# Performance work log

Hardware: AMD Instinct MI355X
Metric: run time of the kernel (lower is better)

The kernel has to match this reference:

```python
"""Hybrid bidirectional encoder trunk (Hymba-style parallel head groups), post-norm with DeepNorm.

Each layer:
  h      = x @ w_in                      single combined projection, columns split among
                                         [attn q | attn k | attn v | sgu u | sgu v]
  attn   = windowed GQA (|t-s| <= 128) with ALiBi distance penalty and per-head sink logit
  sgu    = chunked spatial gating unit: gelu -> u * (W_s @ LN(v) + b) over 128-position chunks
  x      = LayerNorm(alpha * x + concat(attn, sgu) @ w_o)
  x      = LayerNorm(alpha * x + SwiGLU(x))
Inputs : x_prompt (BATCH, SEQ, D_MODEL), x_sample (DEC_BATCH, DEC_SEQ, D_MODEL), weights stacked over DEPTH.
Outputs: (y_prompt (BATCH, SEQ, D_MODEL), y_sample (DEC_BATCH, DEC_SEQ, D_MODEL)).
"""
import math
import jax, jax.numpy as jnp
from jax import lax
import numpy as np

D_MODEL = 2048
BATCH = 8
SEQ = 2048
DEPTH = 1
DEC_BATCH = 4
DEC_SEQ = 2048

HEAD_DIM = 128
N_HEADS = 8
N_KV_HEADS = 2
ATTN_WIDTH = N_HEADS * HEAD_DIM
KV_WIDTH = N_KV_HEADS * HEAD_DIM
N_SGU_GROUPS = 8
SGU_GROUP_DIM = 128
SGU_WIDTH = N_SGU_GROUPS * SGU_GROUP_DIM
MIX_WIDTH = ATTN_WIDTH + SGU_WIDTH
IN_WIDTH = ATTN_WIDTH + 2 * KV_WIDTH + 2 * SGU_WIDTH
BLOCK = 128
WINDOW = 128
D_FF = int(math.ceil(8 * D_MODEL / 3 / 256) * 256)
LN_EPS = 1e-5
NEG_INF = -1e30
DEEPNORM_ALPHA = (2.0 * DEPTH) ** 0.25
DEEPNORM_BETA = (8.0 * DEPTH) ** -0.25


def _layer_norm(x, g, b):
    xf = x.astype(jnp.float32)
    mu = jnp.mean(xf, axis=-1, keepdims=True)
    xc = xf - mu
    var = jnp.mean(xc * xc, axis=-1, keepdims=True)
    y = xc * lax.rsqrt(var + LN_EPS) * g.astype(jnp.float32) + b.astype(jnp.float32)
    return y.astype(x.dtype)


def _alibi_slopes():
    h = np.arange(1, N_HEADS + 1, dtype=np.float32)
    return jnp.asarray(2.0 ** (-8.0 * h / N_HEADS), dtype=jnp.float32)


def _window_attention(q, k, v, sink):
    B, S, H, D = q.shape
    Hkv = k.shape[2]
    G = H // Hkv
    NC = S // BLOCK
    qb = q.reshape(B, NC, BLOCK, Hkv, G, D)
    pad = ((0, 0), (BLOCK, BLOCK), (0, 0), (0, 0))
    kp = jnp.pad(k, pad).reshape(B, NC + 2, BLOCK, Hkv, D)
    vp = jnp.pad(v, pad).reshape(B, NC + 2, BLOCK, Hkv, D)
    kb = jnp.concatenate([kp[:, :-2], kp[:, 1:-1], kp[:, 2:]], axis=2)
    vb = jnp.concatenate([vp[:, :-2], vp[:, 1:-1], vp[:, 2:]], axis=2)
    scale = 1.0 / math.sqrt(D)
    s = jnp.einsum('bcqhgd,bckhd->bchgqk', qb, kb,
                   preferred_element_type=jnp.float32) * scale
    rel = jnp.arange(3 * BLOCK)[None, :] - BLOCK - jnp.arange(BLOCK)[:, None]
    dist = jnp.abs(rel)
    kpos = jnp.arange(NC)[:, None] * BLOCK - BLOCK + jnp.arange(3 * BLOCK)[None, :]
    valid = (dist <= WINDOW)[None] & ((kpos >= 0) & (kpos < S))[:, None, :]
    slopes = _alibi_slopes().reshape(Hkv, G)
    s = s - slopes[:, :, None, None] * dist.astype(jnp.float32)
    s = jnp.where(valid[None, :, None, None], s, NEG_INF)
    sk = sink.astype(jnp.float32).reshape(Hkv, G)[None, None, :, :, None]
    m = jnp.maximum(jnp.max(s, axis=-1), sk)
    p = jnp.exp(s - m[..., None])
    den = jnp.sum(p, axis=-1) + jnp.exp(sk - m)
    w = (p / den[..., None]).astype(v.dtype)
    o = jnp.einsum('bchgqk,bckhd->bcqhgd', w, vb)
    return o.reshape(B, S, H * D)


def _chunk_sgu(z, ln_g, ln_b, w_s, b_s):
    B, S, _ = z.shape
    NC = S // BLOCK
    u, gv = z[..., :SGU_WIDTH], z[..., SGU_WIDTH:]
    gv = _layer_norm(gv, ln_g, ln_b)
    gv = gv.reshape(B, NC, BLOCK, N_SGU_GROUPS, SGU_GROUP_DIM)
    mixed = jnp.einsum('gts,bcsgd->bctgd', w_s.astype(gv.dtype), gv) + b_s.T[:, :, None].astype(gv.dtype)
    return u * mixed.reshape(B, S, SGU_WIDTH)


def _layer(x, w_in, ln_sgu_g, ln_sgu_b, w_s, b_s, attn_sink, w_o,
           ln1_g, ln1_b, w_gate, w_up, w_down, ln2_g, ln2_b):
    B, S, _ = x.shape
    h = x @ w_in
    o0 = ATTN_WIDTH
    o1 = o0 + KV_WIDTH
    o2 = o1 + KV_WIDTH
    q = h[..., :o0].reshape(B, S, N_HEADS, HEAD_DIM)
    k = h[..., o0:o1].reshape(B, S, N_KV_HEADS, HEAD_DIM)
    v = h[..., o1:o2].reshape(B, S, N_KV_HEADS, HEAD_DIM)
    attn = _window_attention(q, k, v, attn_sink)
    sgu = _chunk_sgu(jax.nn.gelu(h[..., o2:]), ln_sgu_g, ln_sgu_b, w_s, b_s)
    mix = jnp.concatenate([attn, sgu], axis=-1) @ w_o
    x = _layer_norm(DEEPNORM_ALPHA * x + mix, ln1_g, ln1_b)
    ff = (jax.nn.silu(x @ w_gate) * (x @ w_up)) @ w_down
    x = _layer_norm(DEEPNORM_ALPHA * x + ff, ln2_g, ln2_b)
    return x


def setup_inputs(seed: int = 0) -> dict:
    key = jax.random.key(seed)
    ks = jax.random.split(key, 16)
    f32 = jnp.float32
    nrm = lambda k, shape, s: jax.random.normal(k, shape, f32) * s
    return {
        "x_prompt": jax.random.normal(ks[0], (BATCH, SEQ, D_MODEL), f32),
        "x_sample": jax.random.normal(ks[1], (DEC_BATCH, DEC_SEQ, D_MODEL), f32),
        "w_in": nrm(ks[2], (DEPTH, D_MODEL, IN_WIDTH), D_MODEL ** -0.5),
        "ln_sgu_g": 1.0 + nrm(ks[3], (DEPTH, SGU_WIDTH), 0.01),
        "ln_sgu_b": nrm(ks[4], (DEPTH, SGU_WIDTH), 0.01),
        "w_s": nrm(ks[5], (DEPTH, N_SGU_GROUPS, BLOCK, BLOCK), BLOCK ** -0.5),
        "b_s": 1.0 + nrm(ks[6], (DEPTH, N_SGU_GROUPS, BLOCK), 0.01),
        "attn_sink": nrm(ks[7], (DEPTH, N_HEADS), 0.5),
        "w_o": nrm(ks[8], (DEPTH, MIX_WIDTH, D_MODEL), MIX_WIDTH ** -0.5 * DEEPNORM_BETA),
        "ln1_g": 1.0 + nrm(ks[9], (DEPTH, D_MODEL), 0.01),
        "ln1_b": nrm(ks[10], (DEPTH, D_MODEL), 0.01),
        "w_gate": nrm(ks[11], (DEPTH, D_MODEL, D_FF), D_MODEL ** -0.5),
        "w_up": nrm(ks[12], (DEPTH, D_MODEL, D_FF), D_MODEL ** -0.5),
        "w_down": nrm(ks[13], (DEPTH, D_FF, D_MODEL), D_FF ** -0.5 * DEEPNORM_BETA),
        "ln2_g": 1.0 + nrm(ks[14], (DEPTH, D_MODEL), 0.01),
        "ln2_b": nrm(ks[15], (DEPTH, D_MODEL), 0.01),
    }


def reference(x_prompt, x_sample, w_in, ln_sgu_g, ln_sgu_b, w_s, b_s, attn_sink, w_o,
              ln1_g, ln1_b, w_gate, w_up, w_down, ln2_g, ln2_b):
    y_prompt = x_prompt
    y_sample = x_sample
    for l in range(DEPTH):
        p = (w_in[l], ln_sgu_g[l], ln_sgu_b[l], w_s[l], b_s[l], attn_sink[l], w_o[l],
             ln1_g[l], ln1_b[l], w_gate[l], w_up[l], w_down[l], ln2_g[l], ln2_b[l])
        y_prompt = _layer(y_prompt, *p)
        y_sample = _layer(y_sample, *p)
    return (y_prompt, y_sample)
```

## Files before the change

kernel.hip:

```cpp
#include <hip/hip_runtime.h>
#include <hip/hip_cooperative_groups.h>
#include <cstdio>
#include <cstdint>
namespace cg = cooperative_groups;

namespace pg8 {
#define PG8_LAS __attribute__((address_space(3)))
typedef unsigned short bf16_t;
typedef short bf16x8 __attribute__((ext_vector_type(8)));
typedef float f32x4 __attribute__((ext_vector_type(4)));
typedef unsigned u32x4 __attribute__((ext_vector_type(4)));
constexpr int BM = 256, BK = 64, HALF = 128, HTB = HALF * BK * 2  , STAGE_BYTES = 8 * HTB, NXCD = 8, WGM = 8;

__host__ __device__ __forceinline__ int lds_byte(int r, int c) { const int st = (r >> 4) * 2 + (c >> 5), rr = r & 15, cc = c & 31, ob = rr * 64 + cc * 2; return st * 1024 + (ob ^ (((ob >> 9) & 1) << 5)); }
__host__ __device__ __forceinline__ void stage_rc(int b, int& R, int& C) { const int st = b / 1024, sb = b % 1024, swz = sb ^ (((sb >> 9) & 1) << 5); R = (st >> 1) * 16 + swz / 64; C = (st & 1) * 32 + (swz % 64) / 2; }
__host__ __device__ __forceinline__ int perm32(int rho) { const int n = rho >> 4, i = rho & 15; return 8 * (i >> 2) + 4 * n + (i & 3); }

struct Unit { int pm, pn; };
struct Gemm { const bf16_t* A; const bf16_t* Bt; int M, N, K; };

struct StaticOrder {
    int nM, nN, nwg, G, c;
    __host__ __device__ void init(int M, int N, int G_, int c_) { nM = M / BM; nN = N / BM; nwg = nM * nN; G = G_; c = c_; }
    __host__ __device__ bool next(int i, Unit& u) const {
// ... 117 lines not shown
    PG8_BAR;
#undef PG8_SA
#undef PG8_SB
#undef PG8_STAGE
#undef PG8_LDA
#undef PG8_LDB
#undef PG8_MMA
#undef PG8_WAIT_V
#undef PG8_WAIT_L
#undef PG8_BAR
#undef PG8_SCHED
}
}

constexpr int NWAVES = 8, NTHR = 512;
constexpr int M = 24576, MP = 16384, DM = 2048, NIN = 3584, DFF = 5632;
constexpr int COL_K = 1024, COL_V = 1280, COL_U = 1536, COL_GV = 2560;
constexpr int NGC = 192;
constexpr float LN_EPS = 1e-5f;
constexpr float ALPHA = 1.189207115002721f;
constexpr float LOG2E = 1.4426950408889634f;

constexpr size_t MiB = 1u << 20;
constexpr size_t WS_WIN = 1 * MiB, WS_WO = 15 * MiB, WS_W13 = 23 * MiB, WS_W2 = 67 * MiB, WS_ST1 = 89 * MiB;
constexpr size_t WS_XB = 90 * MiB;
constexpr size_t WS_H = 186 * MiB;
constexpr size_t WS_MIX = 354 * MiB;
constexpr size_t WS_HID = 186 * MiB;
constexpr size_t WS_END = 450 * MiB;
static_assert(WS_H + (size_t)M * NIN * 2 == WS_MIX && WS_MIX + (size_t)M * DM * 2 == WS_END && WS_HID + (size_t)M * DFF * 2 == WS_END, "ws map");

constexpr int LDS_BYTES = 131072 + 4096;

#define GAS __attribute__((address_space(1)))
#define LAS __attribute__((address_space(3)))
typedef unsigned short bf16;
typedef unsigned v4u __attribute__((ext_vector_type(4)));
typedef unsigned v2u __attribute__((ext_vector_type(2)));
typedef float f32x4 __attribute__((ext_vector_type(4)));
typedef float f32x2 __attribute__((ext_vector_type(2)));
typedef short bf16x8 __attribute__((ext_vector_type(8)));
using pg8::cvt_pk_bf16;
#define LDS_WAIT() asm volatile("s_waitcnt lgkmcnt(0)" ::: "memory")
__device__ __forceinline__ float bf_lo(unsigned w) { return __uint_as_float(w << 16); }
__device__ __forceinline__ float bf_hi(unsigned w) { return __uint_as_float(w & 0xffff0000u); }
__device__ __forceinline__ float wave_sum(float v) {
#pragma unroll
    for (int o = 1; o < 64; o <<= 1) v += __shfl_xor(v, o);
    return v;
}
__device__ __forceinline__ float gelu_tanh(float x) {
    const float t = x * (-2.3022082f + (-0.10294324f) * x * x);
    return x * __builtin_amdgcn_rcpf(1.0f + __builtin_amdgcn_exp2f(t));
}
__device__ __forceinline__ float silu_f(float x) { return x * __builtin_amdgcn_rcpf(1.0f + __builtin_amdgcn_exp2f(-LOG2E * x)); }

struct EpiH {
    static constexpr bool PERM = true;
    bf16* O;
    __device__ __forceinline__ void operator()(const f32x4 (&acc)[2][2][4][2], const pg8::Unit& u, int wr, int wc, int fr, int fq) const {
        const int row0 = u.pm * 256 + wr * 64 + fr, col0 = u.pn * 256 + wc * 32 + 8 * fq;
        const bool act = u.pn >= 6;
#pragma unroll
        for (int ai = 0; ai < 2; ++ai)
#pragma unroll
            for (int m = 0; m < 4; ++m) { bf16* rowp = O + (size_t)(row0 + ai * 128 + m * 16) * NIN + col0;
#pragma unroll
                for (int bj = 0; bj < 2; ++bj) { f32x4 v0 = acc[ai][bj][m][0], v1 = acc[ai][bj][m][1];
                    if (act) {
#pragma unroll
                        for (int i = 0; i < 4; ++i) { v0[i] = gelu_tanh(v0[i]); v1[i] = gelu_tanh(v1[i]); } }
                    v4u w; w.x = cvt_pk_bf16(v0[0], v0[1]); w.y = cvt_pk_bf16(v0[2], v0[3]); w.z = cvt_pk_bf16(v1[0], v1[1]); w.w = cvt_pk_bf16(v1[2], v1[3]);
                    *(v4u*)(rowp + bj * 128) = w; } }
    }
};
struct EpiY1 {
    static constexpr bool PERM = false;
    const float* xp; const float* xs; float* Y;
    __device__ __forceinline__ void operator()(const f32x4 (&acc)[2][2][4][2], const pg8::Unit& u, int wr, int wc, int fr, int fq) const {
        const int row0 = u.pm * 256 + wr * 64 + fr, col0 = u.pn * 256 + wc * 32 + 4 * fq;
        const float* xb = (u.pm < MP / 256) ? xp : xs - (size_t)MP * DM;
#pragma unroll
        for (int ai = 0; ai < 2; ++ai)
#pragma unroll
            for (int m = 0; m < 4; ++m) { const size_t off = (size_t)(row0 + ai * 128 + m * 16) * DM + col0;
#pragma unroll
                for (int bj = 0; bj < 2; ++bj)
#pragma unroll
                    for (int n = 0; n < 2; ++n) { const f32x4 xv = *(const f32x4*)(xb + off + bj * 128 + n * 16);
                        *(f32x4*)(Y + off + bj * 128 + n * 16) = xv * ALPHA + acc[ai][bj][m][n]; } }
    }
};
struct EpiHid {
    static constexpr bool PERM = true;
    bf16* O;
    __device__ __forceinline__ void operator()(const f32x4 (&acc)[2][2][4][2], const pg8::Unit& u, int wr, int wc, int fr, int fq) const {
// ... 55 lines not shown
    for (int m = gw; m < M; m += NGW) {
        const f32x4* xr = (const f32x4*)(src + (size_t)m * DM) + lane;
        f32x4 v[8]; float s = 0.f;
#pragma unroll
        for (int j = 0; j < 8; ++j) { v[j] = xr[64 * j]; s += (v[j].x + v[j].y) + (v[j].z + v[j].w); }
        const float mean = wave_sum(s) * (1.f / DM); float s2 = 0.f;
#pragma unroll
        for (int j = 0; j < 8; ++j) { v[j] = v[j] - mean; s2 += (v[j].x * v[j].x + v[j].y * v[j].y) + (v[j].z * v[j].z + v[j].w * v[j].w); }
        const float rstd = 1.f / sqrtf(wave_sum(s2) * (1.f / DM) + LN_EPS);
        if (FINAL) {
            f32x4* o = (f32x4*)(dstf + (size_t)m * DM) + lane;
#pragma unroll
            for (int j = 0; j < 8; ++j) o[64 * j] = (v[j] * rstd) * gg[j] + bb[j];
        } else {
            v2u* o = (v2u*)(dstb + (size_t)m * DM) + lane;
#pragma unroll
            for (int j = 0; j < 8; ++j) { const f32x4 y = (v[j] * rstd) * gg[j] + bb[j]; v2u w; w.x = cvt_pk_bf16(y.x, y.y); w.y = cvt_pk_bf16(y.z, y.w); o[64 * j] = w; }
            if (lane == 0) { stats[2 * m] = mean; stats[2 * m + 1] = rstd; }
        }
    }
}

constexpr int VT_PITCH = 784;
__device__ __forceinline__ void attn_unit(LAS unsigned char* lds, const bf16* H, bf16* MIX, const float* sink, int gc, int h, int tid, int wave, int lane) {
    const int c = gc & 15, kv = h >> 2, fr = lane & 15, fq = lane >> 4;
    const int rowq0 = gc * 128, roww0 = rowq0 - 128;
    const bool v0 = (c != 0), v2 = (c != 15);
    __syncthreads();
    {
        const bf16* Kg = H + COL_K + 128 * kv;
#pragma unroll
        for (int it = 0; it < 12; ++it) { const int ch = tid + it * NTHR, row = ch >> 4, cc = ch & 15, kb = row >> 7;
            const int grow = roww0 + row + ((kb == 0 && !v0) ? 128 : 0) - ((kb == 2 && !v2) ? 128 : 0);
            const v4u v = *(const v4u*)(Kg + (size_t)grow * NIN + cc * 8);
            const int g = (((row >> 3) & 3) << 2) | (row & 3);
            *(LAS v4u*)(lds + row * 256 + ((cc ^ g) << 4)) = v; }
    }
    bf16x8 qf[4];
    { const bf16* Qg = H + (size_t)(rowq0 + 16 * wave + fr) * NIN + 128 * h + 8 * fq;
#pragma unroll
      for (int ks = 0; ks < 4; ++ks) qf[ks] = *(const bf16x8*)(Qg + 32 * ks); }
    __syncthreads();
    f32x4 S[24];
#pragma unroll
    for (int j = 0; j < 24; ++j) {
        S[j] = (f32x4){0.f, 0.f, 0.f, 0.f};
        const int krow = 32 * (j >> 1) + 8 * (fr >> 2) + 4 * (j & 1) + (fr & 3);
#pragma unroll
        for (int ks = 0; ks < 4; ++ks) { const bf16x8 kf = *(const LAS bf16x8*)(lds + krow * 256 + (((4 * ks + fq) ^ fr) << 4));
            S[j] = __builtin_amdgcn_mfma_f32_16x16x32_bf16(kf, qf[ks], S[j], 0, 0, 0); }
        if (j & 1) __builtin_amdgcn_sched_barrier(0);
    }
    const float sc2 = 0.08838834764831845f * LOG2E, slope2 = __builtin_amdgcn_exp2f(-(float)(h + 1)) * LOG2E, sink2 = sink[h] * LOG2E;
    const int qi = 16 * wave + fr;
    float mx = sink2;
    const float pen0 = v0 ? 0.f : -1e30f, pen2 = v2 ? 0.f : -1e30f;
    int rel0 = 8 * fq - 128 - qi;
    asm volatile("" : "+v"(rel0));
#pragma unroll
    for (int j = 0; j < 24; ++j) { const int kb = j >> 3; const float pen = kb == 0 ? pen0 : (kb == 2 ? pen2 : 0.f);
#pragma unroll
        for (int i = 0; i < 4; ++i) { const int rel = rel0 + (32 * (j >> 1) + 4 * (j & 1) + i); const int dist = __builtin_abs(rel); const int over = max(dist - 128, 0);
            const float s = (S[j][i] * sc2 - slope2 * (float)dist) - 1e30f * (float)over + pen;
            S[j][i] = s; mx = fmaxf(mx, s); } }
    mx = fmaxf(mx, __shfl_xor(mx, 16)); mx = fmaxf(mx, __shfl_xor(mx, 32));
    float sum = 0.f;
#pragma unroll
    for (int j = 0; j < 24; ++j)
#pragma unroll
        for (int i = 0; i < 4; ++i) { const float p = __builtin_amdgcn_exp2f(S[j][i] - mx); S[j][i] = p; sum += p; }
    sum += __shfl_xor(sum, 16); sum += __shfl_xor(sum, 32);
    const float inv = 1.0f / (sum + __builtin_amdgcn_exp2f(sink2 - mx));
    v4u pf[12];
#pragma unroll
    for (int p = 0; p < 12; ++p) { pf[p].x = cvt_pk_bf16(S[2 * p][0], S[2 * p][1]); pf[p].y = cvt_pk_bf16(S[2 * p][2], S[2 * p][3]);
        pf[p].z = cvt_pk_bf16(S[2 * p + 1][0], S[2 * p + 1][1]); pf[p].w = cvt_pk_bf16(S[2 * p + 1][2], S[2 * p + 1][3]); }
    __syncthreads();
    {
        const bf16* Vg = H + COL_V + 128 * kv;
        for (int blk = tid; blk < 768; blk += NTHR) { const int kb = blk >> 8, r = blk & 255, sblk = r >> 4, dblk = r & 15;
            const int key0 = 128 * kb + 8 * sblk;
            const int grow = roww0 + key0 + ((kb == 0 && !v0) ? 128 : 0) - ((kb == 2 && !v2) ? 128 : 0);
            v4u in[8];
#pragma unroll
            for (int jj = 0; jj < 8; ++jj) in[jj] = *(const v4u*)(Vg + (size_t)(grow + jj) * NIN + 8 * dblk);
#pragma unroll
            for (int i = 0; i < 8; ++i) { v4u o;
#pragma unroll
                for (int t = 0; t < 4; ++t) { const unsigned a = in[2 * t][i >> 1], b = in[2 * t + 1][i >> 1];
                    o[t] = (i & 1) ? ((a >> 16) | (b & 0xffff0000u)) : ((a & 0xffffu) | (b << 16)); }
                *(LAS v4u*)(lds + (8 * dblk + i) * VT_PITCH + key0 * 2) = o; } }
    }
    __syncthreads();
    bf16* Og = MIX + (size_t)(rowq0 + 16 * wave + fr) * DM + 128 * h + 4 * fq;
#pragma unroll
    for (int dt = 0; dt < 8; ++dt) {
        f32x4 o = (f32x4){0.f, 0.f, 0.f, 0.f};
#pragma unroll
        for (int p = 0; p < 12; ++p) {
            const bf16x8 vf = *(const LAS bf16x8*)(lds + (16 * dt + fr) * VT_PITCH + (32 * p + 8 * fq) * 2);
            o = __builtin_amdgcn_mfma_f32_16x16x32_bf16(vf, __builtin_bit_cast(bf16x8, pf[p]), o, 0, 0, 0); }
        v2u w; w.x = cvt_pk_bf16(o[0] * inv, o[1] * inv); w.y = cvt_pk_bf16(o[2] * inv, o[3] * inv);
        *(v2u*)(Og + 16 * dt) = w;
        __builtin_amdgcn_sched_barrier(0);
    }
}

constexpr int GT_PITCH = 272, GT_BYTES = 128 * GT_PITCH;
__device__ __forceinline__ void sgu_unit(LAS unsigned char* lds, const bf16* H, bf16* MIX, const float* lng, const float* lnb, const float* w_s, const float* b_s, int gc, int tid, int wave, int lane) {
    const int r0 = gc * 128, fr = lane & 15, fq = lane >> 4;
    LAS f32x2* ST = (LAS f32x2*)lds;
    LAS unsigned char* GT = lds + 1024;
    __syncthreads();
    {
        const int l16 = lane & 15;
#pragma unroll 1
        for (int it = 0; it < 4; ++it) { const int row = 16 * wave + 4 * it + (lane >> 4);
            const bf16* p = H + (size_t)(r0 + row) * NIN + COL_GV + 8 * l16;
            v4u x[8]; float s = 0.f;
#pragma unroll
            for (int jj = 0; jj < 8; ++jj) { x[jj] = *(const v4u*)(p + 128 * jj);
#pragma unroll
                for (int t = 0; t < 4; ++t) s += bf_lo(x[jj][t]) + bf_hi(x[jj][t]); }
            s += __shfl_xor(s, 1); s += __shfl_xor(s, 2); s += __shfl_xor(s, 4); s += __shfl_xor(s, 8);
            const float mean = s * (1.f / 1024.f); float q = 0.f;
#pragma unroll
            for (int jj = 0; jj < 8; ++jj)
#pragma unroll
                for (int t = 0; t < 4; ++t) { const float a = bf_lo(x[jj][t]) - mean, b = bf_hi(x[jj][t]) - mean; q += a * a + b * b; }
            q += __shfl_xor(q, 1); q += __shfl_xor(q, 2); q += __shfl_xor(q, 4); q += __shfl_xor(q, 8);
            if (l16 == 0) ST[row] = (f32x2){mean, 1.f / sqrtf(q * (1.f / 1024.f) + LN_EPS)}; }
    }
    __syncthreads();
#pragma unroll 1
    for (int gp = 0; gp < 4; ++gp) {
        { const int gsel = tid >> 8, r = tid & 255, sblk = r >> 4, dblk = r & 15, g = 2 * gp + gsel, ch0 = 128 * g + 8 * dblk;
          const f32x4 ga = *(const f32x4*)(lng + ch0), gb = *(const f32x4*)(lng + ch0 + 4), ba = *(const f32x4*)(lnb + ch0), bb = *(const f32x4*)(lnb + ch0 + 4);
          const float gam[8] = {ga.x, ga.y, ga.z, ga.w, gb.x, gb.y, gb.z, gb.w}, bet[8] = {ba.x, ba.y, ba.z, ba.w, bb.x, bb.y, bb.z, bb.w};
          v4u in[8];
#pragma unroll
          for (int jj = 0; jj < 8; ++jj) in[jj] = *(const v4u*)(H + (size_t)(r0 + 8 * sblk + jj) * NIN + COL_GV + ch0);
          f32x2 st[8];
#pragma unroll
          for (int jj = 0; jj < 8; ++jj) st[jj] = ST[8 * sblk + jj];
#pragma unroll
          for (int i = 0; i < 8; ++i) { v4u o;
#pragma unroll
              for (int t = 0; t < 4; ++t) { const unsigned a = in[2 * t][i >> 1], b = in[2 * t + 1][i >> 1];
                  const float xa = (i & 1) ? bf_hi(a) : bf_lo(a), xb = (i & 1) ? bf_hi(b) : bf_lo(b);
                  o[t] = cvt_pk_bf16((xa - st[2 * t].x) * st[2 * t].y * gam[i] + bet[i], (xb - st[2 * t + 1].x) * st[2 * t + 1].y * gam[i] + bet[i]); }
              *(LAS v4u*)(GT + gsel * GT_BYTES + (8 * dblk + i) * GT_PITCH + 16 * sblk) = o; } }
        __syncthreads();
        { const int gsel = wave >> 2, tq = wave & 3, g = 2 * gp + gsel;
          bf16x8 wf[2][4];
#pragma unroll
          for (int tt = 0; tt < 2; ++tt)
#pragma unroll
              for (int ks = 0; ks < 4; ++ks) { const float* wp = w_s + (size_t)(g * 128 + 32 * tq + 16 * tt + fr) * 128 + 32 * ks + 8 * fq;
                  const f32x4 a = *(const f32x4*)wp, b = *(const f32x4*)(wp + 4);
                  v4u w; w.x = cvt_pk_bf16(a.x, a.y); w.y = cvt_pk_bf16(a.z, a.w); w.z = cvt_pk_bf16(b.x, b.y); w.w = cvt_pk_bf16(b.z, b.w);
                  wf[tt][ks] = __builtin_bit_cast(bf16x8, w); }
          const LAS unsigned char* Gb = GT + gsel * GT_BYTES + fr * GT_PITCH + 16 * fq;
#pragma unroll
          for (int dt = 0; dt < 8; ++dt) {
              f32x4 a0 = (f32x4){0.f, 0.f, 0.f, 0.f}, a1 = a0;
#pragma unroll
              for (int ks = 0; ks < 4; ++ks) { const bf16x8 gf = *(const LAS bf16x8*)(Gb + 16 * dt * GT_PITCH + 64 * ks);
                  a0 = __builtin_amdgcn_mfma_f32_16x16x32_bf16(gf, wf[0][ks], a0, 0, 0, 0);
                  a1 = __builtin_amdgcn_mfma_f32_16x16x32_bf16(gf, wf[1][ks], a1, 0, 0, 0); }
#pragma unroll
              for (int tt = 0; tt < 2; ++tt) { const int t = 32 * tq + 16 * tt + fr; const float bias = b_s[g * 128 + t]; const f32x4 a = tt ? a1 : a0;
                  const v2u uu = *(const v2u*)(H + (size_t)(r0 + t) * NIN + COL_U + 128 * g + 16 * dt + 4 * fq);
                  v2u w; w.x = cvt_pk_bf16(bf_lo(uu.x) * (a[0] + bias), bf_hi(uu.x) * (a[1] + bias)); w.y = cvt_pk_bf16(bf_lo(uu.y) * (a[2] + bias), bf_hi(uu.y) * (a[3] + bias));
                  *(v2u*)(MIX + (size_t)(r0 + t) * DM + 1024 + 128 * g + 16 * dt + 4 * fq) = w; }
          } }
        __syncthreads();
    }
}

#ifndef PH_MASK
#define PH_MASK 0xff
#endif
__global__ void __launch_bounds__(NTHR, 2) fwd_megakernel(Args args) {
    extern __shared__ __attribute__((aligned(16))) unsigned char lds_raw[];
    cg::grid_group grid = cg::this_grid();
    LAS unsigned char* lds = (LAS unsigned char*)lds_raw;
    const int tid = threadIdx.x, lane = tid & 63, wave = __builtin_amdgcn_readfirstlane(tid >> 6);
    const int G = gridDim.x, bx = blockIdx.x;
    const int vcu = (G % 8 == 0) ? (bx % 8) * (G / 8) + bx / 8 : bx;
    unsigned char* ws = args.ws;
    const float* xp = args.in[0]; const float* xs = args.in[1];
    const float* w_in = args.in[2]; const float* ln_sgu_g = args.in[3]; const float* ln_sgu_b = args.in[4]; const float* w_s = args.in[5]; const float* b_s = args.in[6];
    const float* sink = args.in[7]; const float* w_o = args.in[8]; const float* ln1_g = args.in[9]; const float* ln1_b = args.in[10];
    const float* w_gate = args.in[11]; const float* w_up = args.in[12]; const float* w_down = args.in[13]; const float* ln2_g = args.in[14]; const float* ln2_b = args.in[15];
    float* out = args.out;
    bf16* WIN_T = (bf16*)(ws + WS_WIN); bf16* WO_T = (bf16*)(ws + WS_WO); bf16* W13_T = (bf16*)(ws + WS_W13); bf16* W2_T = (bf16*)(ws + WS_W2);
    float* ST1 = (float*)(ws + WS_ST1);
    bf16* XB = (bf16*)(ws + WS_XB); bf16* Hb = (bf16*)(ws + WS_H); bf16* MIX = (bf16*)(ws + WS_MIX); bf16* HID = (bf16*)(ws + WS_HID);
    const int gw = vcu * NWAVES + wave, NGW = G * NWAVES;

    if constexpr ((PH_MASK & 1) != 0) {
        LAS float* scr = (LAS float*)(lds + wave * 16384);
        constexpr int I_IN = (DM / 64) * (NIN / 32), I_O = (DM / 64) * (DM / 32), I_G = (DM / 64) * (DFF / 32), I_D = (DFF / 64) * (DM / 32);
        constexpr int NITEMS = I_IN + I_O + 2 * I_G + I_D;
        for (int it = gw; it < NITEMS; it += NGW) {
            int r = it;
            if (r < I_IN) { const int nb = r % (NIN / 32), kb = r / (NIN / 32); p0_transpose_item(w_in, DM, NIN, WIN_T, 32 * nb, 64 * kb, 32 * nb, scr, lane); continue; } r -= I_IN;
            if (r < I_O) { const int nb = r % (DM / 32), kb = r / (DM / 32); p0_transpose_item(w_o, DM, DM, WO_T, 32 * nb, 64 * kb, 32 * nb, scr, lane); continue; } r -= I_O;
            if (r < 2 * I_G) { const int up = r >= I_G ? 1 : 0; if (up) r -= I_G; const int nb = r % (DFF / 32), kb = r / (DFF / 32), n0 = 32 * nb;
                p0_transpose_item(up ? w_up : w_gate, DM, DFF, W13_T, (n0 >> 7) * 256 + up * 128 + (n0 & 127), 64 * kb, n0, scr, lane); continue; } r -= 2 * I_G;
            { const int nb = r % (DM / 32), kb = r / (DM / 32); p0_transpose_item(w_down, DFF, DM, W2_T, 32 * nb, 64 * kb, 32 * nb, scr, lane); }
        }
        const size_t n8 = (size_t)M * DM / 8, nthr = (size_t)G * NTHR;
        for (size_t i = (size_t)bx * NTHR + tid; i < n8; i += nthr) { const size_t e = i * 8;
            const float* src = (e < (size_t)MP * DM) ? xp + e : xs + (e - (size_t)MP * DM);
            const f32x4 a = *(const f32x4*)src, b = *(const f32x4*)(src + 4);
            v4u w; w.x = cvt_pk_bf16(a.x, a.y); w.y = cvt_pk_bf16(a.z, a.w); w.z = cvt_pk_bf16(b.x, b.y); w.w = cvt_pk_bf16(b.z, b.w);
            *(v4u*)(XB + e) = w; }
    }
    grid.sync();
    if constexpr ((PH_MASK & 2) != 0) { pg8::Gemm g{XB, WIN_T, M, NIN, DM}; pg8::StaticOrder S; S.init(M, NIN, G, bx); EpiH E{Hb};
      pg8::gemm_phase<EpiH, pg8::StaticOrder, true, true>(lds, g, S, E); }
    grid.sync();
    if constexpr ((PH_MASK & 4) != 0) { int tid2 = threadIdx.x; asm volatile("" : "+v"(tid2)); const int tid = tid2, lane = tid & 63, wave = __builtin_amdgcn_readfirstlane(tid >> 6);
      for (int it = vcu; it < NGC + NGC * 8; it += G) {
#ifndef NO_SGU
        if (it < NGC) sgu_unit(lds, Hb, MIX, ln_sgu_g, ln_sgu_b, w_s, b_s, it, tid, wave, lane);
#endif
#ifndef NO_ATTN
        if (it >= NGC) { const int a = it - NGC; attn_unit(lds, Hb, MIX, sink, a >> 3, a & 7, tid, wave, lane); }
#endif
    } }
    grid.sync();
    if constexpr ((PH_MASK & 8) != 0) { pg8::Gemm g{MIX, WO_T, M, DM, DM}; pg8::StaticOrder S; S.init(M, DM, G, bx); EpiY1 E{xp, xs, out};
      pg8::gemm_phase<EpiY1, pg8::StaticOrder, true, true>(lds, g, S, E); }
    grid.sync();
    if constexpr ((PH_MASK & 16) != 0) ln_rows<false>(out, nullptr, XB, ST1, ln1_g, ln1_b, gw, NGW, lane);
    grid.sync();
    if constexpr ((PH_MASK & 32) != 0) { pg8::Gemm g{XB, W13_T, M, 2 * DFF, DM}; pg8::StaticOrder S; S.init(M, 2 * DFF, G, bx); EpiHid E{HID};
      pg8::gemm_phase<EpiHid, pg8::StaticOrder, true, true>(lds, g, S, E); }
    grid.sync();
    if constexpr ((PH_MASK & 64) != 0) { pg8::Gemm g{HID, W2_T, M, DM, DFF}; pg8::StaticOrder S; S.init(M, DM, G, bx); EpiY2 E{out, ST1, ln1_g, ln1_b};
      pg8::gemm_phase<EpiY2, pg8::StaticOrder, true, true>(lds, g, S, E); }
    grid.sync();
    if constexpr ((PH_MASK & 128) != 0) ln_rows<true>(out, out, nullptr, nullptr, ln2_g, ln2_b, gw, NGW, lane);
}

extern "C" void kernel_launch(void* const* d_in, const int* in_sizes, int n_in, void* d_out, int out_size, void* d_ws, size_t ws_size, hipStream_t stream) {
    static int grid = 0;
    if (grid == 0) {
        if (n_in != 16 || out_size != M * DM || ws_size < WS_END) { fprintf(stderr, "kernel_launch: unexpected shapes (n_in %d, out %d, ws %zu)\n", n_in, out_size, ws_size); grid = -1; return; }
        int dev = 0, cus = 0, per_cu = 0;
        hipGetDevice(&dev);
        hipDeviceGetAttribute(&cus, hipDeviceAttributeMultiprocessorCount, dev);
        if (hipFuncSetAttribute((const void*)fwd_megakernel, hipFuncAttributeMaxDynamicSharedMemorySize, LDS_BYTES) != hipSuccess) { fprintf(stderr, "kernel_launch: hipFuncSetAttribute failed\n"); grid = -1; return; }
        if (hipOccupancyMaxActiveBlocksPerMultiprocessor(&per_cu, (const void*)fwd_megakernel, NTHR, LDS_BYTES) != hipSuccess || per_cu < 1) { fprintf(stderr, "kernel_launch: occupancy query says %d\n", per_cu); per_cu = 1; }
        (void)hipGetLastError();
        grid = cus;
        fprintf(stderr, "kernel_launch: grid %d (cus %d, per_cu %d)\n", grid, cus, per_cu);
    }
    if (grid < 0) return;
    Args a{};
// ... 7 lines not shown
```

Measured before the change: 2.308 ms.

## Fuse SGU LayerNorm stats into projection epilogue and pair attention heads per unit

The input-projection epilogue now accumulates per-row sum and sum-of-squares of the gated SGU v columns with atomics, so the SGU stage no longer re-reads rows to compute LayerNorm statistics. The w_s spatial weight is converted to bf16 once in the setup phase. Attention units now handle two query heads sharing a KV head, reuse the loaded K tile for both, and skip the structurally masked key blocks by computing only 9 score tiles per wave instead of 12. V is prefetched into registers before the score computation. SGU work is split into finer per-group-pair units. Variance is computed as E[x²]−mean², which is less numerically stable than the two-pass form. Also adds a DUP_MASK phase-repetition macro for profiling, off by default.

New measurement: 2.238 ms. 1.03x faster.

```diff
diff --git a/kernel.hip b/kernel.hip
--- a/kernel.hip
+++ b/kernel.hip
@@ -163,6 +163,7 @@
 constexpr float LOG2E = 1.4426950408889634f;
 
 constexpr size_t MiB = 1u << 20;
+constexpr size_t WS_WSB = 0, WS_GST = 512 * 1024;
 constexpr size_t WS_WIN = 1 * MiB, WS_WO = 15 * MiB, WS_W13 = 23 * MiB, WS_W2 = 67 * MiB, WS_ST1 = 89 * MiB;
 constexpr size_t WS_XB = 90 * MiB;
 constexpr size_t WS_H = 186 * MiB;
@@ -198,21 +199,27 @@
 
 struct EpiH {
     static constexpr bool PERM = true;
-    bf16* O;
+    bf16* O; float* gst;
     __device__ __forceinline__ void operator()(const f32x4 (&acc)[2][2][4][2], const pg8::Unit& u, int wr, int wc, int fr, int fq) const {
         const int row0 = u.pm * 256 + wr * 64 + fr, col0 = u.pn * 256 + wc * 32 + 8 * fq;
-        const bool act = u.pn >= 6;
+        const bool act = u.pn >= 6, stat = u.pn >= 10;
 #pragma unroll
         for (int ai = 0; ai < 2; ++ai)
 #pragma unroll
             for (int m = 0; m < 4; ++m) { bf16* rowp = O + (size_t)(row0 + ai * 128 + m * 16) * NIN + col0;
+                float rs = 0.f, rq = 0.f;
 #pragma unroll
                 for (int bj = 0; bj < 2; ++bj) { f32x4 v0 = acc[ai][bj][m][0], v1 = acc[ai][bj][m][1];
                     if (act) {
 #pragma unroll
                         for (int i = 0; i < 4; ++i) { v0[i] = gelu_tanh(v0[i]); v1[i] = gelu_tanh(v1[i]); } }
                     v4u w; w.x = cvt_pk_bf16(v0[0], v0[1]); w.y = cvt_pk_bf16(v0[2], v0[3]); w.z = cvt_pk_bf16(v1[0], v1[1]); w.w = cvt_pk_bf16(v1[2], v1[3]);
-                    *(v4u*)(rowp + bj * 128) = w; } }
+                    *(v4u*)(rowp + bj * 128) = w;
+                    if (stat) {
+#pragma unroll
+                        for (int t = 0; t < 4; ++t) { const float a = bf_lo(w[t]), b = bf_hi(w[t]); rs += a + b; rq += a * a + b * b; } } }
+                if (stat) { rs += __shfl_xor(rs, 16); rs += __shfl_xor(rs, 32); rq += __shfl_xor(rq, 16); rq += __shfl_xor(rq, 32);
+                    if (fq == 0) { float* gp = gst + 2 * (size_t)(row0 + ai * 128 + m * 16); unsafeAtomicAdd(gp, rs); unsafeAtomicAdd(gp + 1, rq); } } }
     }
 };
 struct EpiY1 {
@@ -314,10 +321,67 @@
 }
 
 constexpr int VT_PITCH = 784;
-__device__ __forceinline__ void attn_unit(LAS unsigned char* lds, const bf16* H, bf16* MIX, const float* sink, int gc, int h, int tid, int wave, int lane) {
-    const int c = gc & 15, kv = h >> 2, fr = lane & 15, fq = lane >> 4;
+__device__ __forceinline__ void attn_head_scores(const LAS unsigned char* kbase, const bf16x8 (&qf)[4], int swz, int p0, float rel0f, float nslope2, float sink2, float pen0, float pen2, v4u (&pf)[9], float& inv) {
+    f32x4 S[18];
+#pragma unroll
+    for (int j = 0; j < 18; ++j) {
+        S[j] = (f32x4){0.f, 0.f, 0.f, 0.f};
+#pragma unroll
+        for (int ks = 0; ks < 4; ++ks) { const bf16x8 kf = *(const LAS bf16x8*)(kbase + (j >> 1) * 8192 + (j & 1) * 1024 + (((4 * ks) ^ swz) << 4));
+            S[j] = __builtin_amdgcn_mfma_f32_16x16x32_bf16(kf, qf[ks], S[j], 0, 0, 0); }
+        if (j & 1) __builtin_amdgcn_sched_barrier(0);
+    }
+    const float sc2 = 0.08838834764831845f * LOG2E;
+    float mx = sink2;
+    asm volatile("" : "+v"(rel0f));
+#pragma unroll
+    for (int t = 0; t < 9; ++t) { const int p = p0 + t; const float pen = p < 4 ? pen0 : (p >= 8 ? pen2 : 0.f);
+#pragma unroll
+        for (int e = 0; e < 2; ++e)
+#pragma unroll
+            for (int i = 0; i < 4; ++i) { const float relf = rel0f + (float)(32 * t + 4 * e + i);
+                float sv = __builtin_fmaf(S[2 * t + e][i], sc2, __builtin_fmaf(__builtin_fabsf(relf), nslope2, pen));
+                if (t == 0 || t == 8) sv = (__builtin_fabsf(relf) > 128.f) ? -1e30f : sv;
+                S[2 * t + e][i] = sv; mx = fmaxf(mx, sv); } }
+    mx = fmaxf(mx, __shfl_xor(mx, 16)); mx = fmaxf(mx, __shfl_xor(mx, 32));
+    float sum = 0.f;
+#pragma unroll
+    for (int j = 0; j < 18; ++j)
+#pragma unroll
+        for (int i = 0; i < 4; ++i) { const float p = __builtin_amdgcn_exp2f(S[j][i] - mx); S[j][i] = p; sum += p; }
+    sum += __shfl_xor(sum, 16); sum += __shfl_xor(sum, 32);
+    inv = 1.0f / (sum + __builtin_amdgcn_exp2f(sink2 - mx));
+#pragma unroll
+    for (int t = 0; t < 9; ++t) { pf[t].x = cvt_pk_bf16(S[2 * t][0], S[2 * t][1]); pf[t].y = cvt_pk_bf16(S[2 * t][2], S[2 * t][3]);
+        pf[t].z = cvt_pk_bf16(S[2 * t + 1][0], S[2 * t + 1][1]); pf[t].w = cvt_pk_bf16(S[2 * t + 1][2], S[2 * t + 1][3]); }
+}
+__device__ __forceinline__ void attn_head_pv(const LAS unsigned char* vbase, const v4u (&pf)[9], float inv, bf16* Og) {
+#pragma unroll
+    for (int dt = 0; dt < 8; ++dt) {
+        f32x4 o = (f32x4){0.f, 0.f, 0.f, 0.f};
+#pragma unroll
+        for (int t = 0; t < 9; ++t) { const bf16x8 vf = *(const LAS bf16x8*)(vbase + 16 * dt * VT_PITCH + 64 * t);
+            o = __builtin_amdgcn_mfma_f32_16x16x32_bf16(vf, __builtin_bit_cast(bf16x8, pf[t]), o, 0, 0, 0); }
+        v2u w; w.x = cvt_pk_bf16(o[0] * inv, o[1] * inv); w.y = cvt_pk_bf16(o[2] * inv, o[3] * inv);
+        *(v2u*)(Og + 16 * dt) = w;
+        __builtin_amdgcn_sched_barrier(0);
+    }
+}
+__device__ __forceinline__ void vt_write(LAS unsigned char* lds, const v4u (&in)[8], int dblk, int key0) {
+#pragma unroll
+    for (int i = 0; i < 8; ++i) { v4u o;
+#pragma unroll
+        for (int t = 0; t < 4; ++t) { const unsigned a = in[2 * t][i >> 1], b = in[2 * t + 1][i >> 1];
+            o[t] = (i & 1) ? ((a >> 16) | (b & 0xffff0000u)) : ((a & 0xffffu) | (b << 16)); }
+        *(LAS v4u*)(lds + (8 * dblk + i) * VT_PITCH + key0 * 2) = o; }
+}
+__device__ __forceinline__ void attn_unit(LAS unsigned char* lds, const bf16* H, bf16* MIX, const float* sink, int gc, int kv, int hp) {
+    int tid_ = threadIdx.x; asm volatile("" : "+v"(tid_));
+    const int tid = tid_, lane = tid & 63, wave = __builtin_amdgcn_readfirstlane(tid >> 6);
+    const int c = gc & 15, fr = lane & 15, fq = lane >> 4, hA = 4 * kv + 2 * hp, hB = hA + 1;
     const int rowq0 = gc * 128, roww0 = rowq0 - 128;
     const bool v0 = (c != 0), v2 = (c != 15);
+    const int p0 = wave >> 1;
     __syncthreads();
     {
         const bf16* Kg = H + COL_K + 128 * kv;
@@ -328,151 +392,91 @@
             const int g = (((row >> 3) & 3) << 2) | (row & 3);
             *(LAS v4u*)(lds + row * 256 + ((cc ^ g) << 4)) = v; }
     }
-    bf16x8 qf[4];
-    { const bf16* Qg = H + (size_t)(rowq0 + 16 * wave + fr) * NIN + 128 * h + 8 * fq;
-#pragma unroll
-      for (int ks = 0; ks < 4; ++ks) qf[ks] = *(const bf16x8*)(Qg + 32 * ks); }
+    bf16x8 qfA[4], qfB[4];
+    { const bf16* Qg = H + (size_t)(rowq0 + 16 * wave + fr) * NIN + 128 * hA + 8 * fq;
+#pragma unroll
+      for (int ks = 0; ks < 4; ++ks) { qfA[ks] = *(const bf16x8*)(Qg + 32 * ks); qfB[ks] = *(const bf16x8*)(Qg + 128 + 32 * ks); } }
+    const int r = tid & 255, sblk = r >> 4, dblk = r & 15;
+    v4u vin0[8], vin1[8];
+    { const bf16* Vg = H + COL_V + 128 * kv + 8 * dblk;
+      const int kb = tid >> 8, key0 = 128 * kb + 8 * sblk, grow = roww0 + key0 + ((kb == 0 && !v0) ? 128 : 0);
+#pragma unroll
+      for (int jj = 0; jj < 8; ++jj) vin0[jj] = *(const v4u*)(Vg + (size_t)(grow + jj) * NIN);
+      if (wave < 4) { const int grow2 = roww0 + 256 + 8 * sblk - (v2 ? 0 : 128);
+#pragma unroll
+          for (int jj = 0; jj < 8; ++jj) vin1[jj] = *(const v4u*)(Vg + (size_t)(grow2 + jj) * NIN); } }
     __syncthreads();
-    f32x4 S[24];
-#pragma unroll
-    for (int j = 0; j < 24; ++j) {
-        S[j] = (f32x4){0.f, 0.f, 0.f, 0.f};
-        const int krow = 32 * (j >> 1) + 8 * (fr >> 2) + 4 * (j & 1) + (fr & 3);
-#pragma unroll
-        for (int ks = 0; ks < 4; ++ks) { const bf16x8 kf = *(const LAS bf16x8*)(lds + krow * 256 + (((4 * ks + fq) ^ fr) << 4));
-            S[j] = __builtin_amdgcn_mfma_f32_16x16x32_bf16(kf, qf[ks], S[j], 0, 0, 0); }
-        if (j & 1) __builtin_amdgcn_sched_barrier(0);
-    }
-    const float sc2 = 0.08838834764831845f * LOG2E, slope2 = __builtin_amdgcn_exp2f(-(float)(h + 1)) * LOG2E, sink2 = sink[h] * LOG2E;
     const int qi = 16 * wave + fr;
-    float mx = sink2;
+    float rel0f = (float)(32 * p0 + 8 * fq - 128 - qi);
+    asm volatile("" : "+v"(rel0f));
     const float pen0 = v0 ? 0.f : -1e30f, pen2 = v2 ? 0.f : -1e30f;
-    int rel0 = 8 * fq - 128 - qi;
-    asm volatile("" : "+v"(rel0));
-#pragma unroll
-    for (int j = 0; j < 24; ++j) { const int kb = j >> 3; const float pen = kb == 0 ? pen0 : (kb == 2 ? pen2 : 0.f);
-#pragma unroll
-        for (int i = 0; i < 4; ++i) { const int rel = rel0 + (32 * (j >> 1) + 4 * (j & 1) + i); const int dist = __builtin_abs(rel); const int over = max(dist - 128, 0);
-            const float s = (S[j][i] * sc2 - slope2 * (float)dist) - 1e30f * (float)over + pen;
-            S[j][i] = s; mx = fmaxf(mx, s); } }
-    mx = fmaxf(mx, __shfl_xor(mx, 16)); mx = fmaxf(mx, __shfl_xor(mx, 32));
-    float sum = 0.f;
-#pragma unroll
-    for (int j = 0; j < 24; ++j)
-#pragma unroll
-        for (int i = 0; i < 4; ++i) { const float p = __builtin_amdgcn_exp2f(S[j][i] - mx); S[j][i] = p; sum += p; }
-    sum += __shfl_xor(sum, 16); sum += __shfl_xor(sum, 32);
-    const float inv = 1.0f / (sum + __builtin_amdgcn_exp2f(sink2 - mx));
-    v4u pf[12];
-#pragma unroll
-    for (int p = 0; p < 12; ++p) { pf[p].x = cvt_pk_bf16(S[2 * p][0], S[2 * p][1]); pf[p].y = cvt_pk_bf16(S[2 * p][2], S[2 * p][3]);
-        pf[p].z = cvt_pk_bf16(S[2 * p + 1][0], S[2 * p + 1][1]); pf[p].w = cvt_pk_bf16(S[2 * p + 1][2], S[2 * p + 1][3]); }
+    const LAS unsigned char* kbase = lds + (32 * p0 + 8 * (fr >> 2) + (fr & 3)) * 256;
+    const int swz = fq ^ fr;
+    v4u pfA[9], pfB[9]; float invA, invB;
+    attn_head_scores(kbase, qfA, swz, p0, rel0f, -__builtin_amdgcn_exp2f(-(float)(hA + 1)) * LOG2E, sink[hA] * LOG2E, pen0, pen2, pfA, invA);
+    attn_head_scores(kbase, qfB, swz, p0, rel0f, -__builtin_amdgcn_exp2f(-(float)(hB + 1)) * LOG2E, sink[hB] * LOG2E, pen0, pen2, pfB, invB);
     __syncthreads();
-    {
-        const bf16* Vg = H + COL_V + 128 * kv;
-        for (int blk = tid; blk < 768; blk += NTHR) { const int kb = blk >> 8, r = blk & 255, sblk = r >> 4, dblk = r & 15;
-            const int key0 = 128 * kb + 8 * sblk;
-            const int grow = roww0 + key0 + ((kb == 0 && !v0) ? 128 : 0) - ((kb == 2 && !v2) ? 128 : 0);
-            v4u in[8];
-#pragma unroll
-            for (int jj = 0; jj < 8; ++jj) in[jj] = *(const v4u*)(Vg + (size_t)(grow + jj) * NIN + 8 * dblk);
-#pragma unroll
-            for (int i = 0; i < 8; ++i) { v4u o;
-#pragma unroll
-                for (int t = 0; t < 4; ++t) { const unsigned a = in[2 * t][i >> 1], b = in[2 * t + 1][i >> 1];
-                    o[t] = (i & 1) ? ((a >> 16) | (b & 0xffff0000u)) : ((a & 0xffffu) | (b << 16)); }
-                *(LAS v4u*)(lds + (8 * dblk + i) * VT_PITCH + key0 * 2) = o; } }
-    }
+    vt_write(lds, vin0, dblk, 128 * (tid >> 8) + 8 * sblk);
+    if (wave < 4) vt_write(lds, vin1, dblk, 256 + 8 * sblk);
     __syncthreads();
-    bf16* Og = MIX + (size_t)(rowq0 + 16 * wave + fr) * DM + 128 * h + 4 * fq;
+    const LAS unsigned char* vbase = lds + fr * VT_PITCH + 64 * p0 + 16 * fq;
+    bf16* Og = MIX + (size_t)(rowq0 + 16 * wave + fr) * DM + 128 * hA + 4 * fq;
+    attn_head_pv(vbase, pfA, invA, Og);
+    attn_head_pv(vbase, pfB, invB, Og + 128);
+}
+
+constexpr int GT_PITCH = 272, GT_BYTES = 128 * GT_PITCH;
+__device__ __forceinline__ void sgu_pair(LAS unsigned char* lds, const bf16* H, bf16* MIX, const float* lng, const float* lnb, const bf16* wsb, const float* b_s, const float* gst, int gc, int gp) {
+    int tid_ = threadIdx.x; asm volatile("" : "+v"(tid_));
+    const int tid = tid_, lane = tid & 63, wave = __builtin_amdgcn_readfirstlane(tid >> 6);
+    const int r0 = gc * 128, fr = lane & 15, fq = lane >> 4;
+    __syncthreads();
+    { const int gsel = tid >> 8, r = tid & 255, sblk = r >> 4, dblk = r & 15, g = 2 * gp + gsel, ch0 = 128 * g + 8 * dblk;
+      const f32x4 ga = *(const f32x4*)(lng + ch0), gb = *(const f32x4*)(lng + ch0 + 4), ba = *(const f32x4*)(lnb + ch0), bb = *(const f32x4*)(lnb + ch0 + 4);
+      const float gam[8] = {ga.x, ga.y, ga.z, ga.w, gb.x, gb.y, gb.z, gb.w}, bet[8] = {ba.x, ba.y, ba.z, ba.w, bb.x, bb.y, bb.z, bb.w};
+      v4u in[8]; f32x2 st[8];
+#pragma unroll
+      for (int jj = 0; jj < 8; ++jj) { in[jj] = *(const v4u*)(H + (size_t)(r0 + 8 * sblk + jj) * NIN + COL_GV + ch0); st[jj] = *(const f32x2*)(gst + 2 * (size_t)(r0 + 8 * sblk + jj)); }
+#pragma unroll
+      for (int jj = 0; jj < 8; ++jj) { const float mean = st[jj].x * (1.f / 1024.f), var = fmaxf(st[jj].y * (1.f / 1024.f) - mean * mean, 0.f); st[jj].x = mean; st[jj].y = 1.f / sqrtf(var + LN_EPS); }
+#pragma unroll
+      for (int i = 0; i < 8; ++i) { v4u o;
+#pragma unroll
+          for (int t = 0; t < 4; ++t) { const unsigned a = in[2 * t][i >> 1], b = in[2 * t + 1][i >> 1];
+              const float xa = (i & 1) ? bf_hi(a) : bf_lo(a), xb = (i & 1) ? bf_hi(b) : bf_lo(b);
+              o[t] = cvt_pk_bf16((xa - st[2 * t].x) * st[2 * t].y * gam[i] + bet[i], (xb - st[2 * t + 1].x) * st[2 * t + 1].y * gam[i] + bet[i]); }
+          *(LAS v4u*)(lds + gsel * GT_BYTES + (8 * dblk + i) * GT_PITCH + 16 * sblk) = o; } }
+    const int gsel = wave >> 2, tq = wave & 3, g = 2 * gp + gsel;
+    bf16x8 wf[2][4];
+#pragma unroll
+    for (int tt = 0; tt < 2; ++tt)
+#pragma unroll
+        for (int ks = 0; ks < 4; ++ks) wf[tt][ks] = *(const bf16x8*)(wsb + (size_t)(g * 128 + 32 * tq + 16 * tt + fr) * 128 + 32 * ks + 8 * fq);
+    __syncthreads();
+    const LAS unsigned char* Gb = lds + gsel * GT_BYTES + fr * GT_PITCH + 16 * fq;
+    const float bias0 = b_s[g * 128 + 32 * tq + fr], bias1 = b_s[g * 128 + 32 * tq + 16 + fr];
 #pragma unroll
     for (int dt = 0; dt < 8; ++dt) {
-        f32x4 o = (f32x4){0.f, 0.f, 0.f, 0.f};
-#pragma unroll
-        for (int p = 0; p < 12; ++p) {
-            const bf16x8 vf = *(const LAS bf16x8*)(lds + (16 * dt + fr) * VT_PITCH + (32 * p + 8 * fq) * 2);
-            o = __builtin_amdgcn_mfma_f32_16x16x32_bf16(vf, __builtin_bit_cast(bf16x8, pf[p]), o, 0, 0, 0); }
-        v2u w; w.x = cvt_pk_bf16(o[0] * inv, o[1] * inv); w.y = cvt_pk_bf16(o[2] * inv, o[3] * inv);
-        *(v2u*)(Og + 16 * dt) = w;
-        __builtin_amdgcn_sched_barrier(0);
-    }
-}
-
-constexpr int GT_PITCH = 272, GT_BYTES = 128 * GT_PITCH;
-__device__ __forceinline__ void sgu_unit(LAS unsigned char* lds, const bf16* H, bf16* MIX, const float* lng, const float* lnb, const float* w_s, const float* b_s, int gc, int tid, int wave, int lane) {
-    const int r0 = gc * 128, fr = lane & 15, fq = lane >> 4;
-    LAS f32x2* ST = (LAS f32x2*)lds;
-    LAS unsigned char* GT = lds + 1024;
-    __syncthreads();
-    {
-        const int l16 = lane & 15;
-#pragma unroll 1
-        for (int it = 0; it < 4; ++it) { const int row = 16 * wave + 4 * it + (lane >> 4);
-            const bf16* p = H + (size_t)(r0 + row) * NIN + COL_GV + 8 * l16;
-            v4u x[8]; float s = 0.f;
-#pragma unroll
-            for (int jj = 0; jj < 8; ++jj) { x[jj] = *(const v4u*)(p + 128 * jj);
-#pragma unroll
-                for (int t = 0; t < 4; ++t) s += bf_lo(x[jj][t]) + bf_hi(x[jj][t]); }
-            s += __shfl_xor(s, 1); s += __shfl_xor(s, 2); s += __shfl_xor(s, 4); s += __shfl_xor(s, 8);
-            const float mean = s * (1.f / 1024.f); float q = 0.f;
-#pragma unroll
-            for (int jj = 0; jj < 8; ++jj)
-#pragma unroll
-                for (int t = 0; t < 4; ++t) { const float a = bf_lo(x[jj][t]) - mean, b = bf_hi(x[jj][t]) - mean; q += a * a + b * b; }
-            q += __shfl_xor(q, 1); q += __shfl_xor(q, 2); q += __shfl_xor(q, 4); q += __shfl_xor(q, 8);
-            if (l16 == 0) ST[row] = (f32x2){mean, 1.f / sqrtf(q * (1.f / 1024.f) + LN_EPS)}; }
-    }
-    __syncthreads();
-#pragma unroll 1
-    for (int gp = 0; gp < 4; ++gp) {
-        { const int gsel = tid >> 8, r = tid & 255, sblk = r >> 4, dblk = r & 15, g = 2 * gp + gsel, ch0 = 128 * g + 8 * dblk;
-          const f32x4 ga = *(const f32x4*)(lng + ch0), gb = *(const f32x4*)(lng + ch0 + 4), ba = *(const f32x4*)(lnb + ch0), bb = *(const f32x4*)(lnb + ch0 + 4);
-          const float gam[8] = {ga.x, ga.y, ga.z, ga.w, gb.x, gb.y, gb.z, gb.w}, bet[8] = {ba.x, ba.y, ba.z, ba.w, bb.x, bb.y, bb.z, bb.w};
-          v4u in[8];
-#pragma unroll
-          for (int jj = 0; jj < 8; ++jj) in[jj] = *(const v4u*)(H + (size_t)(r0 + 8 * sblk + jj) * NIN + COL_GV + ch0);
-          f32x2 st[8];
-#pragma unroll
-          for (int jj = 0; jj < 8; ++jj) st[jj] = ST[8 * sblk + jj];
-#pragma unroll
-          for (int i = 0; i < 8; ++i) { v4u o;
-#pragma unroll
-              for (int t = 0; t < 4; ++t) { const unsigned a = in[2 * t][i >> 1], b = in[2 * t + 1][i >> 1];
-                  const float xa = (i & 1) ? bf_hi(a) : bf_lo(a), xb = (i & 1) ? bf_hi(b) : bf_lo(b);
-                  o[t] = cvt_pk_bf16((xa - st[2 * t].x) * st[2 * t].y * gam[i] + bet[i], (xb - st[2 * t + 1].x) * st[2 * t + 1].y * gam[i] + bet[i]); }
-              *(LAS v4u*)(GT + gsel * GT_BYTES + (8 * dblk + i) * GT_PITCH + 16 * sblk) = o; } }
-        __syncthreads();
-        { const int gsel = wave >> 2, tq = wave & 3, g = 2 * gp + gsel;
-          bf16x8 wf[2][4];
-#pragma unroll
-          for (int tt = 0; tt < 2; ++tt)
-#pragma unroll
-              for (int ks = 0; ks < 4; ++ks) { const float* wp = w_s + (size_t)(g * 128 + 32 * tq + 16 * tt + fr) * 128 + 32 * ks + 8 * fq;
-                  const f32x4 a = *(const f32x4*)wp, b = *(const f32x4*)(wp + 4);
-                  v4u w; w.x = cvt_pk_bf16(a.x, a.y); w.y = cvt_pk_bf16(a.z, a.w); w.z = cvt_pk_bf16(b.x, b.y); w.w = cvt_pk_bf16(b.z, b.w);
-                  wf[tt][ks] = __builtin_bit_cast(bf16x8, w); }
-          const LAS unsigned char* Gb = GT + gsel * GT_BYTES + fr * GT_PITCH + 16 * fq;
-#pragma unroll
-          for (int dt = 0; dt < 8; ++dt) {
-              f32x4 a0 = (f32x4){0.f, 0.f, 0.f, 0.f}, a1 = a0;
-#pragma unroll
-              for (int ks = 0; ks < 4; ++ks) { const bf16x8 gf = *(const LAS bf16x8*)(Gb + 16 * dt * GT_PITCH + 64 * ks);
-                  a0 = __builtin_amdgcn_mfma_f32_16x16x32_bf16(gf, wf[0][ks], a0, 0, 0, 0);
-                  a1 = __builtin_amdgcn_mfma_f32_16x16x32_bf16(gf, wf[1][ks], a1, 0, 0, 0); }
-#pragma unroll
-              for (int tt = 0; tt < 2; ++tt) { const int t = 32 * tq + 16 * tt + fr; const float bias = b_s[g * 128 + t]; const f32x4 a = tt ? a1 : a0;
-                  const v2u uu = *(const v2u*)(H + (size_t)(r0 + t) * NIN + COL_U + 128 * g + 16 * dt + 4 * fq);
-                  v2u w; w.x = cvt_pk_bf16(bf_lo(uu.x) * (a[0] + bias), bf_hi(uu.x) * (a[1] + bias)); w.y = cvt_pk_bf16(bf_lo(uu.y) * (a[2] + bias), bf_hi(uu.y) * (a[3] + bias));
-                  *(v2u*)(MIX + (size_t)(r0 + t) * DM + 1024 + 128 * g + 16 * dt + 4 * fq) = w; }
-          } }
-        __syncthreads();
+        f32x4 a0 = (f32x4){0.f, 0.f, 0.f, 0.f}, a1 = a0;
+#pragma unroll
+        for (int ks = 0; ks < 4; ++ks) { const bf16x8 gf = *(const LAS bf16x8*)(Gb + 16 * dt * GT_PITCH + 64 * ks);
+            a0 = __builtin_amdgcn_mfma_f32_16x16x32_bf16(gf, wf[0][ks], a0, 0, 0, 0);
+            a1 = __builtin_amdgcn_mfma_f32_16x16x32_bf16(gf, wf[1][ks], a1, 0, 0, 0); }
+#pragma unroll
+        for (int tt = 0; tt < 2; ++tt) { const int t = 32 * tq + 16 * tt + fr; const float bias = tt ? bias1 : bias0; const f32x4 a = tt ? a1 : a0;
+            const v2u uu = *(const v2u*)(H + (size_t)(r0 + t) * NIN + COL_U + 128 * g + 16 * dt + 4 * fq);
+            v2u w; w.x = cvt_pk_bf16(bf_lo(uu.x) * (a[0] + bias), bf_hi(uu.x) * (a[1] + bias)); w.y = cvt_pk_bf16(bf_lo(uu.y) * (a[2] + bias), bf_hi(uu.y) * (a[3] + bias));
+            *(v2u*)(MIX + (size_t)(r0 + t) * DM + 1024 + 128 * g + 16 * dt + 4 * fq) = w; }
     }
 }
 
 #ifndef PH_MASK
 #define PH_MASK 0xff
 #endif
+#ifndef DUP_MASK
+#define DUP_MASK 0
+#endif
+#define REP(k) for (int rep_ = 0; rep_ < (((DUP_MASK >> (k)) & 1) ? 2 : 1); ++rep_, (rep_ < (((DUP_MASK >> (k)) & 1) ? 2 : 1) ? grid.sync() : (void)0))
 __global__ void __launch_bounds__(NTHR, 2) fwd_megakernel(Args args) {
     extern __shared__ __attribute__((aligned(16))) unsigned char lds_raw[];
     cg::grid_group grid = cg::this_grid();
@@ -487,11 +491,11 @@
     const float* w_gate = args.in[11]; const float* w_up = args.in[12]; const float* w_down = args.in[13]; const float* ln2_g = args.in[14]; const float* ln2_b = args.in[15];
     float* out = args.out;
     bf16* WIN_T = (bf16*)(ws + WS_WIN); bf16* WO_T = (bf16*)(ws + WS_WO); bf16* W13_T = (bf16*)(ws + WS_W13); bf16* W2_T = (bf16*)(ws + WS_W2);
-    float* ST1 = (float*)(ws + WS_ST1);
+    float* ST1 = (float*)(ws + WS_ST1); float* GST = (float*)(ws + WS_GST); bf16* WSB = (bf16*)(ws + WS_WSB);
     bf16* XB = (bf16*)(ws + WS_XB); bf16* Hb = (bf16*)(ws + WS_H); bf16* MIX = (bf16*)(ws + WS_MIX); bf16* HID = (bf16*)(ws + WS_HID);
     const int gw = vcu * NWAVES + wave, NGW = G * NWAVES;
 
-    if constexpr ((PH_MASK & 1) != 0) {
+    REP(0) if constexpr ((PH_MASK & 1) != 0) {
         LAS float* scr = (LAS float*)(lds + wave * 16384);
         constexpr int I_IN = (DM / 64) * (NIN / 32), I_O = (DM / 64) * (DM / 32), I_G = (DM / 64) * (DFF / 32), I_D = (DFF / 64) * (DM / 32);
         constexpr int NITEMS = I_IN + I_O + 2 * I_G + I_D;
@@ -503,6 +507,10 @@
                 p0_transpose_item(up ? w_up : w_gate, DM, DFF, W13_T, (n0 >> 7) * 256 + up * 128 + (n0 & 127), 64 * kb, n0, scr, lane); continue; } r -= 2 * I_G;
             { const int nb = r % (DM / 32), kb = r / (DM / 32); p0_transpose_item(w_down, DFF, DM, W2_T, 32 * nb, 64 * kb, 32 * nb, scr, lane); }
         }
+        { const int gt = bx * NTHR + tid;
+          if (gt < M * 2 / 4) ((f32x4*)GST)[gt] = (f32x4){0.f, 0.f, 0.f, 0.f};
+          if (gt < 8 * 128 * 128 / 8) { const f32x4 a = *(const f32x4*)(w_s + 8 * gt), b = *(const f32x4*)(w_s + 8 * gt + 4);
+              v4u w; w.x = cvt_pk_bf16(a.x, a.y); w.y = cvt_pk_bf16(a.z, a.w); w.z = cvt_pk_bf16(b.x, b.y); w.w = cvt_pk_bf16(b.z, b.w); *(v4u*)(WSB + 8 * gt) = w; } }
         const size_t n8 = (size_t)M * DM / 8, nthr = (size_t)G * NTHR;
         for (size_t i = (size_t)bx * NTHR + tid; i < n8; i += nthr) { const size_t e = i * 8;
             const float* src = (e < (size_t)MP * DM) ? xp + e : xs + (e - (size_t)MP * DM);
@@ -511,25 +519,25 @@
             *(v4u*)(XB + e) = w; }
     }
     grid.sync();
-    if constexpr ((PH_MASK & 2) != 0) { pg8::Gemm g{XB, WIN_T, M, NIN, DM}; pg8::StaticOrder S; S.init(M, NIN, G, bx); EpiH E{Hb};
+    REP(1) if constexpr ((PH_MASK & 2) != 0) { pg8::Gemm g{XB, WIN_T, M, NIN, DM}; pg8::StaticOrder S; S.init(M, NIN, G, bx); EpiH E{Hb, GST};
       pg8::gemm_phase<EpiH, pg8::StaticOrder, true, true>(lds, g, S, E); }
     grid.sync();
-    if constexpr ((PH_MASK & 4) != 0) { int tid2 = threadIdx.x; asm volatile("" : "+v"(tid2)); const int tid = tid2, lane = tid & 63, wave = __builtin_amdgcn_readfirstlane(tid >> 6);
-      for (int it = vcu; it < NGC + NGC * 8; it += G) {
+    REP(2) if constexpr ((PH_MASK & 4) != 0) {
+      for (int it = vcu; it < NGC * 8; it += G) {
+#ifndef NO_ATTN
+        if (it < NGC * 4) attn_unit(lds, Hb, MIX, sink, it >> 2, (it >> 1) & 1, it & 1);
+#endif
 #ifndef NO_SGU
-        if (it < NGC) sgu_unit(lds, Hb, MIX, ln_sgu_g, ln_sgu_b, w_s, b_s, it, tid, wave, lane);
-#endif
-#ifndef NO_ATTN
-        if (it >= NGC) { const int a = it - NGC; attn_unit(lds, Hb, MIX, sink, a >> 3, a & 7, tid, wave, lane); }
+        if (it >= NGC * 4) { const int a = it - NGC * 4; sgu_pair(lds, Hb, MIX, ln_sgu_g, ln_sgu_b, WSB, b_s, GST, a >> 2, a & 3); }
 #endif
     } }
     grid.sync();
-    if constexpr ((PH_MASK & 8) != 0) { pg8::Gemm g{MIX, WO_T, M, DM, DM}; pg8::StaticOrder S; S.init(M, DM, G, bx); EpiY1 E{xp, xs, out};
+    REP(3) if constexpr ((PH_MASK & 8) != 0) { pg8::Gemm g{MIX, WO_T, M, DM, DM}; pg8::StaticOrder S; S.init(M, DM, G, bx); EpiY1 E{xp, xs, out};
       pg8::gemm_phase<EpiY1, pg8::StaticOrder, true, true>(lds, g, S, E); }
     grid.sync();
-    if constexpr ((PH_MASK & 16) != 0) ln_rows<false>(out, nullptr, XB, ST1, ln1_g, ln1_b, gw, NGW, lane);
-    grid.sync();
-    if constexpr ((PH_MASK & 32) != 0) { pg8::Gemm g{XB, W13_T, M, 2 * DFF, DM}; pg8::StaticOrder S; S.init(M, 2 * DFF, G, bx); EpiHid E{HID};
+    REP(4) if constexpr ((PH_MASK & 16) != 0) ln_rows<false>(out, nullptr, XB, ST1, ln1_g, ln1_b, gw, NGW, lane);
+    grid.sync();
+    REP(5) if constexpr ((PH_MASK & 32) != 0) { pg8::Gemm g{XB, W13_T, M, 2 * DFF, DM}; pg8::StaticOrder S; S.init(M, 2 * DFF, G, bx); EpiHid E{HID};
       pg8::gemm_phase<EpiHid, pg8::StaticOrder, true, true>(lds, g, S, E); }
     grid.sync();
     if constexpr ((PH_MASK & 64) != 0) { pg8::Gemm g{HID, W2_T, M, DM, DFF}; pg8::StaticOrder S; S.init(M, DM, G, bx); EpiY2 E{out, ST1, ln1_g, ln1_b};
```
